# Optimization experiments

Hardware: AMD Instinct MI355X
Metric: run time of the kernel (lower is better)

The kernel has to match this reference:

```python
import math
import jax, jax.numpy as jnp
from jax import lax

D_MODEL = 1024
BATCH = 16
SEQ = 2048
DEPTH = 4

GRID_W = 64
CTX_LEN = 256
HEAD_DIM = 64
ROPE_BASE = 10000.0
EPS = 1e-6
Q_BLOCK = 128
N_MOD = 6
D_FF = 4 * D_MODEL
N_EVEN = (DEPTH + 1) // 2
N_ODD = DEPTH // 2

GQA_Q_HEADS = 12
GQA_KV_HEADS = 4
GQA_GROUP = GQA_Q_HEADS // GQA_KV_HEADS
GQA_Q_W = GQA_Q_HEADS * HEAD_DIM
GQA_KV_W = GQA_KV_HEADS * HEAD_DIM
SSM_WIDTH = 256
SSM_GROUP = 16
SSM_GROUPS = SSM_WIDTH // SSM_GROUP
SSM_STATE = 64
SSM_DT_MIN = 0.001
SSM_DT_MAX = 0.1
EVEN_IN_W = GQA_Q_W + 2 * GQA_KV_W + SSM_WIDTH
EVEN_MIX_W = GQA_Q_W + SSM_WIDTH

MLA_HEADS = 8
MLA_Q_RANK = 512
MLA_KV_RANK = 256
MLA_NOPE = 64
MLA_ROPE = 32
MLA_QK = MLA_NOPE + MLA_ROPE
MLA_V = 64
NA_HEADS = 8
NA_W = NA_HEADS * HEAD_DIM
NA_WIN_R = 8
NA_WIN_C = 16
ODD_IN_W = MLA_Q_RANK + MLA_KV_RANK + MLA_ROPE + 3 * NA_W
ODD_MIX_W = MLA_HEADS * MLA_V + NA_W


def rms_norm(x, g):
    xf = x.astype(jnp.float32)
    y = xf * lax.rsqrt(jnp.mean(jnp.square(xf), axis=-1, keepdims=True) + EPS)
    return (y * g.astype(jnp.float32)).astype(x.dtype)


def modulate(x, g, shift, scale):
    return rms_norm(x, g) * (1 + scale) + shift


def axial_rope_tables(n_tokens, rot_dim):
    t = jnp.arange(n_tokens)
    rows = (t // GRID_W).astype(jnp.float32)
    cols = (t % GRID_W).astype(jnp.float32)
    axis_dim = rot_dim // 2
    freqs = ROPE_BASE ** (-jnp.arange(0, axis_dim, 2, dtype=jnp.float32) / axis_dim)
    ang_r = rows[:, None] * freqs
    ang_c = cols[:, None] * freqs
    ang = jnp.concatenate([ang_r, ang_r, ang_c, ang_c], axis=-1)
    return jnp.cos(ang), jnp.sin(ang)


def apply_axial_rope(x, cos, sin):
    xf = x.astype(jnp.float32)
    x1, x2, x3, x4 = jnp.split(xf, 4, axis=-1)
    rot = jnp.concatenate([-x2, x1, -x4, x3], axis=-1)
    return (xf * cos[:, None, :] + rot * sin[:, None, :]).astype(x.dtype)


def blocked_attention(q, k, v, scale):
    b, n = q.shape[:2]
    nb = n // Q_BLOCK
    qb = jnp.swapaxes(q.reshape((b, nb, Q_BLOCK) + q.shape[2:]), 0, 1)

    def one_block(qblk):
        s = jnp.einsum('bqkgd,bskd->bkgqs', qblk, k, preferred_element_type=jnp.float32) * scale
        p = jax.nn.softmax(s, axis=-1).astype(v.dtype)
        return jnp.einsum('bkgqs,bskd->bqkgd', p, v)

    out = lax.map(one_block, qb)
    return jnp.swapaxes(out, 0, 1).reshape((b, n) + out.shape[3:])


def s5_discretize(lam_re, lam_im, log_dt, b_re, b_im):
    f32 = jnp.float32
    lam_re, lam_im = lam_re.astype(f32), lam_im.astype(f32)
    dt = jnp.exp(log_dt.astype(f32))[:, None]
    mag = jnp.exp(lam_re * dt)
    a_re = mag * jnp.cos(lam_im * dt)
    a_im = mag * jnp.sin(lam_im * dt)
    den = jnp.square(lam_re) + jnp.square(lam_im)
    f_re = ((a_re - 1.0) * lam_re + a_im * lam_im) / den
    f_im = (a_im * lam_re - (a_re - 1.0) * lam_im) / den
    b_re, b_im = b_re.astype(f32), b_im.astype(f32)
    bb_re = f_re[..., None] * b_re - f_im[..., None] * b_im
    bb_im = f_re[..., None] * b_im + f_im[..., None] * b_re
    return a_re, a_im, bb_re, bb_im


def _complex_affine_combine(e1, e2):
    a1r, a1i, b1r, b1i = e1
    a2r, a2i, b2r, b2i = e2
    return (a2r * a1r - a2i * a1i, a2r * a1i + a2i * a1r,
            a2r * b1r - a2i * b1i + b2r, a2r * b1i + a2i * b1r + b2i)


def s5_scan(u, a_re, a_im, bb_re, bb_im, h0=None):
    n = u.shape[1]
    bu_re = jnp.einsum('bngp,gsp->bngs', u, bb_re)
    bu_im = jnp.einsum('bngp,gsp->bngs', u, bb_im)
    shape = (1, n) + a_re.shape
    ar = jnp.broadcast_to(a_re, shape)
    ai = jnp.broadcast_to(a_im, shape)
    p_re, p_im, h_re, h_im = lax.associative_scan(_complex_affine_combine, (ar, ai, bu_re, bu_im), axis=1)
    if h0 is not None:
        h0_re, h0_im = h0[0][:, None], h0[1][:, None]
        h_re = h_re + p_re * h0_re - p_im * h0_im
        h_im = h_im + p_re * h0_im + p_im * h0_re
    return h_re, h_im


def s5_readout(h_re, h_im, c_re, c_im):
    return jnp.einsum('bngs,gps->bngp', h_re, c_re) - jnp.einsum('bngs,gps->bngp', h_im, c_im)


def maybe_flip(t, d):
    return t[:, ::-1] if d == 1 else t


def s5_mixer(u_lat, u_ctx, lam_re, lam_im, log_dt, b_re, b_im, c_re, c_im, d_skip, w_glu, b_glu, need_ctx):
    f32 = jnp.float32
    out_dtype = u_lat.dtype

    def grouped(u):
        return u.astype(f32).reshape(u.shape[:2] + (SSM_GROUPS, SSM_GROUP))

    ul, uc = grouped(u_lat), grouped(u_ctx)
    d_g = d_skip.astype(f32).reshape(SSM_GROUPS, SSM_GROUP)
    y_lat = d_g * ul
    y_ctx = d_g * uc if need_ctx else None
    for d in range(2):
        a_re, a_im, bb_re, bb_im = s5_discretize(lam_re[d], lam_im[d], log_dt[d], b_re[d], b_im[d])
        cr, ci = c_re[d].astype(f32), c_im[d].astype(f32)
        hc_re, hc_im = s5_scan(maybe_flip(uc, d), a_re, a_im, bb_re, bb_im)
        hl_re, hl_im = s5_scan(maybe_flip(ul, d), a_re, a_im, bb_re, bb_im, h0=(hc_re[:, -1], hc_im[:, -1]))
        y_lat = y_lat + maybe_flip(s5_readout(hl_re, hl_im, cr, ci), d)
        if need_ctx:
            y_ctx = y_ctx + maybe_flip(s5_readout(hc_re, hc_im, cr, ci), d)
    wg, bg = w_glu.astype(f32), b_glu.astype(f32)

    def glu(y):
        y = jax.nn.gelu(y.reshape(y.shape[:2] + (SSM_WIDTH,)))
        return (y * jax.nn.sigmoid(y @ wg + bg)).astype(out_dtype)

    return glu(y_lat), (glu(y_ctx) if need_ctx else None)


def even_mixer(h_lat, h_ctx, w_in, w_out, g_q, g_k, lam_re, lam_im, log_dt, b_re, b_im, c_re, c_im,
               d_skip, w_glu, b_glu, need_ctx):
    b, n, _ = h_lat.shape
    n_ctx = h_ctx.shape[1]
    cos, sin = axial_rope_tables(n, HEAD_DIM)
    cuts = [GQA_Q_W, GQA_Q_W + GQA_KV_W, GQA_Q_W + 2 * GQA_KV_W]

    def project(h):
        t = h.shape[:2]
        q, k, v, u = jnp.split(h @ w_in, cuts, axis=-1)
        q = rms_norm(q.reshape(t + (GQA_Q_HEADS, HEAD_DIM)), g_q)
        k = rms_norm(k.reshape(t + (GQA_KV_HEADS, HEAD_DIM)), g_k)
        v = v.reshape(t + (GQA_KV_HEADS, HEAD_DIM))
        return q, k, v, u

    def grouped_q(q):
        return q.reshape(q.shape[:2] + (GQA_KV_HEADS, GQA_GROUP, HEAD_DIM))

    q_l, k_l, v_l, u_l = project(h_lat)
    q_c, k_c, v_c, u_c = project(h_ctx)
    q_l = apply_axial_rope(q_l, cos, sin)
    k_l = apply_axial_rope(k_l, cos, sin)
    scale = HEAD_DIM ** -0.5
    att_l = blocked_attention(grouped_q(q_l), jnp.concatenate([k_c, k_l], axis=1),
                              jnp.concatenate([v_c, v_l], axis=1), scale).reshape(b, n, GQA_Q_W)
    ssm_l, ssm_c = s5_mixer(u_l, u_c, lam_re, lam_im, log_dt, b_re, b_im, c_re, c_im, d_skip, w_glu, b_glu, need_ctx)
    out_l = jnp.concatenate([att_l, ssm_l], axis=-1) @ w_out
    out_c = None
    if need_ctx:
        att_c = blocked_attention(grouped_q(q_c), k_c, v_c, scale).reshape(b, n_ctx, GQA_Q_W)
        out_c = jnp.concatenate([att_c, ssm_c], axis=-1) @ w_out
    return out_l, out_c


def neighbourhood_attention(q, k, v, k_ctx, v_ctx, rpb, rows):
    b, n, h, dh = q.shape
    wr = min(NA_WIN_R, rows)
    n_loc = wr * NA_WIN_C
    scale = dh ** -0.5
    kg = k.reshape(b, rows, GRID_W, h, dh)
    vg = v.reshape(b, rows, GRID_W, h, dh)
    qg = jnp.swapaxes(q.reshape(b, rows, GRID_W, h, dh), 0, 1)
    row_start = jnp.clip(jnp.arange(rows) - wr // 2, 0, rows - wr)
    q_col = jnp.arange(GRID_W)
    col_idx = jnp.clip(q_col - NA_WIN_C // 2, 0, GRID_W - NA_WIN_C)[:, None] + jnp.arange(NA_WIN_C)
    col_bias = rpb[:, :, col_idx - q_col[:, None] + (NA_WIN_C - 1)]

    def one_row(args):
        r, q_row = args
        rs = row_start[r]
        kw = lax.dynamic_slice_in_dim(kg, rs, wr, axis=1)[:, :, col_idx]
        vw = lax.dynamic_slice_in_dim(vg, rs, wr, axis=1)[:, :, col_idx]
        bias = jnp.transpose(col_bias[:, rs + jnp.arange(wr) - r + (NA_WIN_R - 1)], (0, 2, 1, 3))
        s_loc = jnp.einsum('bqhd,bjqchd->bhqjc', q_row, kw, preferred_element_type=jnp.float32) * scale + bias
        s_ctx = jnp.einsum('bqhd,bshd->bhqs', q_row, k_ctx, preferred_element_type=jnp.float32) * scale
        s = jnp.concatenate([s_loc.reshape(b, h, GRID_W, n_loc), s_ctx], axis=-1)
        p = jax.nn.softmax(s, axis=-1).astype(v.dtype)
        p_loc = p[..., :n_loc].reshape(b, h, GRID_W, wr, NA_WIN_C)
        return (jnp.einsum('bhqjc,bjqchd->bqhd', p_loc, vw)
                + jnp.einsum('bhqs,bshd->bqhd', p[..., n_loc:], v_ctx))

    out = lax.map(one_row, (jnp.arange(rows), qg))
    return jnp.swapaxes(out, 0, 1).reshape(b, n, h * dh)


def odd_mixer(h_lat, h_ctx, w_in, w_out, g_cq, g_ckv, w_uq, w_ukv, g_mq, g_mk, g_nq, g_nk, rpb, need_ctx):
    b, n, _ = h_lat.shape
    n_ctx = h_ctx.shape[1]
    rows = n // GRID_W
    cos, sin = axial_rope_tables(n, MLA_ROPE)
    c1 = MLA_Q_RANK
    c2 = c1 + MLA_KV_RANK
    c3 = c2 + MLA_ROPE
    cuts = [c1, c2, c3, c3 + NA_W, c3 + 2 * NA_W]

    def project(h):
        t = h.shape[:2]
        cq, ckv, kr, nq, nk, nv = jnp.split(h @ w_in, cuts, axis=-1)
        q = (rms_norm(cq, g_cq) @ w_uq).reshape(t + (MLA_HEADS, MLA_QK))
        kv = (rms_norm(ckv, g_ckv) @ w_ukv).reshape(t + (MLA_HEADS, MLA_NOPE + MLA_V))
        k = jnp.concatenate([kv[..., :MLA_NOPE],
                             jnp.broadcast_to(kr[:, :, None, :], t + (MLA_HEADS, MLA_ROPE))], axis=-1)
        mla = (rms_norm(q, g_mq), rms_norm(k, g_mk), kv[..., MLA_NOPE:])
        na = (rms_norm(nq.reshape(t + (NA_HEADS, HEAD_DIM)), g_nq),
              rms_norm(nk.reshape(t + (NA_HEADS, HEAD_DIM)), g_nk),
              nv.reshape(t + (NA_HEADS, HEAD_DIM)))
        return mla, na

    def rope_tail(t):
# ... rest of the reference not shown
```

## Files before the change

kernel.hip:

```cpp
#include <hip/hip_runtime.h>
#include <hip/hip_cooperative_groups.h>
#include <cstdio>
namespace cg = cooperative_groups;

typedef unsigned short u16;
using bf16x8 = __attribute__((ext_vector_type(8))) short;
using f32x16 = __attribute__((ext_vector_type(16))) float;
using f32x4 = __attribute__((ext_vector_type(4))) float;
typedef __attribute__((ext_vector_type(2))) __bf16 bf2_t;
using u32x4 = __attribute__((ext_vector_type(4))) unsigned;
#define DI __device__ __forceinline__
#define MFMA32(a, b, c) __builtin_amdgcn_mfma_f32_32x32x16_bf16((a), (b), (c), 0, 0, 0)
#define MFMA16(a, b, c) __builtin_amdgcn_mfma_f32_16x16x32_bf16((a), (b), (c), 0, 0, 0)

#ifndef DUP_MASK
#define DUP_MASK 0
#endif
#define DUPN(bit) (((DUP_MASK) >> (bit)) & 1 ? 2 : 1)
constexpr int NTHR = 256;
constexpr int NLAT = 32768, NTOK = 36864, SP = 2304;
constexpr float EPSF = 1e-6f;
constexpr float LOG2E = 1.4426950408889634f;
constexpr int SMEM_BYTES = 73728;
constexpr int CP = 132;

constexpr size_t SZ_EIN = 1536ull * 1024 * 2, SZ_SQ = 1024ull * 1024 * 2, SZ_OIN = 2432ull * 1024 * 2;
constexpr size_t SZ_UQ = 1024ull * 512 * 2, SZ_UKV = 1024ull * 256 * 2, SZ_GLU = 256ull * 256 * 2;
constexpr size_t OFF_EIN = 0;
constexpr size_t OFF_EOUT = OFF_EIN + 2 * SZ_EIN;
constexpr size_t OFF_OIN = OFF_EOUT + 2 * SZ_SQ;
constexpr size_t OFF_OOUT = OFF_OIN + 2 * SZ_OIN;
constexpr size_t OFF_UQ = OFF_OOUT + 2 * SZ_SQ;
constexpr size_t OFF_UKV = OFF_UQ + 2 * SZ_UQ;
constexpr size_t OFF_GLU = OFF_UKV + 2 * SZ_UKV;
constexpr size_t OFF_FF1 = OFF_GLU + 2 * SZ_GLU;
constexpr size_t OFF_FF2 = OFF_FF1 + 4096ull * 1024 * 2;
constexpr size_t OFF_MODV = OFF_FF2 + 4096ull * 1024 * 2;
constexpr size_t OFF_ROPE = OFF_MODV + 4ull * 17 * 6144 * 4;
constexpr size_t OFF_SA = OFF_ROPE + 16384;
constexpr size_t OFF_SAL = OFF_SA + 4096 * 8;
constexpr size_t OFF_SBB = OFF_SAL + 4096 * 8;
constexpr size_t OFF_BAR = OFF_SBB + 4096ull * 32 * 4;
constexpr size_t OFF_XC = OFF_BAR + 16384;
constexpr size_t OFF_ABUF = OFF_XC + 4096ull * 1024 * 4;
constexpr size_t OFF_R1 = OFF_ABUF + (size_t)NTOK * 1024 * 2;
constexpr size_t E_Q = OFF_R1;
constexpr size_t E_K = E_Q + 16ull * 12 * SP * 64 * 2;
constexpr size_t E_VT = E_K + 16ull * 4 * SP * 64 * 2;
constexpr size_t E_U = E_VT + 16ull * 4 * SP * 64 * 2;
constexpr size_t E_E = E_U + (size_t)NTOK * 256 * 4;
constexpr size_t E_YG = E_E + 16ull * 16 * 2 * 36 * 64 * 8;
constexpr size_t O_CQ = OFF_R1;
constexpr size_t O_CKV = O_CQ + (size_t)NTOK * 512 * 2;
constexpr size_t O_KR = O_CKV + (size_t)NTOK * 256 * 2;
constexpr size_t O_PS = O_KR + (size_t)NTOK * 32 * 4;
constexpr size_t O_NQ = O_PS + (size_t)NTOK * 8 * 4;
constexpr size_t O_NK = O_NQ + 16ull * 8 * SP * 64 * 2;
constexpr size_t O_NVT = O_NK + 16ull * 8 * SP * 64 * 2;
constexpr size_t O_MQ = O_NVT + 16ull * 8 * SP * 64 * 2;
constexpr size_t O_MK = O_MQ + 16ull * 8 * SP * 96 * 2;
constexpr size_t O_MVT = O_MK + 16ull * 8 * SP * 96 * 2;
constexpr size_t O_END = O_MVT + 16ull * 8 * SP * 64 * 2;
constexpr size_t OFF_H = OFF_R1;

struct P {
  const float *x, *c, *ctx, *c_ctx, *w_mod, *b_mod, *g_norm1, *g_norm2, *w_ff1, *w_ff2;
  const float *e_w_in, *e_w_out, *e_g_q, *e_g_k, *lam_re, *lam_im, *log_dt, *b_re, *b_im, *c_re, *c_im, *ssm_d, *w_glu, *b_glu;
  const float *o_w_in, *o_w_out, *g_cq, *g_ckv, *w_uq, *w_ukv, *g_mq, *g_mk, *g_nq, *g_nk, *rpb;
  float* out;
  char* ws;
};

DI unsigned pack2(float a, float b) { bf2_t v; v[0] = (__bf16)a; v[1] = (__bf16)b; return __builtin_bit_cast(unsigned, v); }
DI u16 f2bf(float a) { __bf16 v = (__bf16)a; return __builtin_bit_cast(u16, v); }
DI float bf2f(u16 v) { return __uint_as_float(((unsigned)v) << 16); }
#define GSYNC() do { for (int dd_ = 0; dd_ < DUPN(4); ++dd_) xcd_barrier(xb); } while (0)
DI int otid() { int t = threadIdx.x; asm volatile("" : "+v"(t)); return t; }
DI int tok_row(int b, int pos) { return pos < 256 ? NLAT + b * 256 + pos : b * 2048 + pos - 256; }


#define XB_TMO      128
#define XB_XCNT(j)  (256  + 64 * (j))
#define XB_XSUB(j)  (1280 + 64 * (j))
#define XB_XGEN(j)  (2304 + 64 * (j))
#define XB_TOP      3328
#define XB_TOPGEN   3392
#define XCD_BAR_WORDS 3456
#define XB_SPIN_CAP (1u << 22)
#define LAS __attribute__((address_space(3)))
DI unsigned xb_ld(unsigned* p) { return __hip_atomic_load(p, __ATOMIC_RELAXED, __HIP_MEMORY_SCOPE_AGENT); }
DI unsigned xb_add(unsigned* p, unsigned v) { return __hip_atomic_fetch_add(p, v, __ATOMIC_RELAXED, __HIP_MEMORY_SCOPE_AGENT); }
DI unsigned xb_xcc_id() { return (unsigned)__builtin_amdgcn_s_getreg((3 << 11) | 20) & 0xFu; }
#define XB_SPIN(cond, bar) do { unsigned _sp = 0; while (cond) { __builtin_amdgcn_s_sleep(1); \
    if ((++_sp & 255u) == 0u) { if (xb_ld(&(bar)[XB_TMO])) break; if (_sp > XB_SPIN_CAP) { atomicAdd(&(bar)[XB_TMO], 1u); break; } } } } while (0)
struct XcdBarrier { unsigned* bar; unsigned x; volatile LAS unsigned* st; };
DI XcdBarrier xcd_barrier_post(unsigned* bar, volatile LAS unsigned* st) {
  XcdBarrier b; b.bar = bar; b.x = xb_xcc_id(); b.st = st;
// ... 201 lines not shown
      float y3 = v[i].w * rstd * gg.w * (1.f + c4.w) + s4.w;
      uint2 o2; o2.x = pack2(y0, y1); o2.y = pack2(y2, y3);
      *(uint2*)(dst + (size_t)R * 1024 + col) = o2;
    }
  }
}

enum { EPI_EVEN_IN = 0, EPI_ODD_IN, EPI_UQ, EPI_UKV, EPI_GLU, EPI_RESID, EPI_RELU2 };

struct EpiArgs {
  int j;
  const float* gate;
  const float* src_lat; const float* src_ctx; float* dst_lat; float* dst_ctx;
};

DI void store16(u16* dst, const float* y) {
  uint4 a, b;
  a.x = pack2(y[0], y[1]); a.y = pack2(y[2], y[3]); a.z = pack2(y[4], y[5]); a.w = pack2(y[6], y[7]);
  b.x = pack2(y[8], y[9]); b.y = pack2(y[10], y[11]); b.z = pack2(y[12], y[13]); b.w = pack2(y[14], y[15]);
  *(uint4*)dst = a; *(uint4*)(dst + 8) = b;
}
DI void load16(const float* s, float* v) {
#pragma unroll
  for (int q = 0; q < 4; ++q) { float4 t = *(const float4*)(s + 4 * q); v[4 * q] = t.x; v[4 * q + 1] = t.y; v[4 * q + 2] = t.z; v[4 * q + 3] = t.w; }
}

DI void epi_head64(const P& p, const float* Cs, int b, int pos0, bool isctx, const float* __restrict__ g, bool rope,
                   u16* __restrict__ dstbase, int H, int head0) {
  const int tid = otid(), sub = tid & 7, hh = sub >> 2, jq = sub & 3;
  const float* rt = (const float*)(p.ws + OFF_ROPE);
#pragma unroll 1
  for (int pass = 0; pass < 4; ++pass) {
    const int row = pass * 32 + (tid >> 3);
    float v[16], pv[16];
    load16(Cs + row * CP + 16 * sub, v);
    float ss = 0.f;
#pragma unroll
    for (int i = 0; i < 16; ++i) ss += v[i] * v[i];
    ss += __shfl_xor(ss, 1); ss += __shfl_xor(ss, 2);
    const float rs = rsqrtf(ss * (1.f / 64.f) + EPSF);
#pragma unroll
    for (int i = 0; i < 16; ++i) v[i] = v[i] * rs * g[16 * jq + i];
    const int pos = pos0 + row;
    if (rope && !isctx) {
      load16(Cs + row * CP + 16 * (sub ^ 1), pv);
      const int lp = pos - 256;
      const int ti = (jq < 2) ? (lp >> 6) : (lp & 63);
      const float sgn = (jq & 1) ? 1.f : -1.f;
#pragma unroll
      for (int i = 0; i < 16; ++i) {
        float pn = pv[i] * rs * g[16 * (jq ^ 1) + i];
        float cs = rt[ti * 16 + i], sn = rt[1024 + ti * 16 + i];
        v[i] = v[i] * cs + sgn * pn * sn;
      }
    }
    store16(dstbase + (((size_t)b * H + head0 + hh) * SP + pos) * 64 + 16 * jq, v);
  }
}

DI void epi_vt(const float* Cs, int b, int pos0, u16* __restrict__ dstbase, int H, int head0, int c0, int ncols, float mul_unused) {
  const int tid = otid();
  const int cl = tid % ncols, tg = tid / ncols, ngrp = NTHR / ncols;
  const int col = c0 + cl;
  const int head = head0 + (cl >> 6), d = cl & 63;
  u16* drow = dstbase + (((size_t)b * H + head) * 64 + d) * SP + pos0;
  for (int tk = tg; tk < 16; tk += ngrp) {
    float y[8];
#pragma unroll
    for (int e = 0; e < 8; ++e) y[e] = Cs[(tk * 8 + e) * CP + col];
    uint4 a; a.x = pack2(y[0], y[1]); a.y = pack2(y[2], y[3]); a.z = pack2(y[4], y[5]); a.w = pack2(y[6], y[7]);
    *(uint4*)(drow + tk * 8) = a;
  }
}

template <int EPI>
DI void epilogue(const P& p, const EpiArgs& ea, float* Cs, int mtile, int ntile) {
  const int tid = otid();
  const int m0 = mtile * 128, n0 = ntile * 128;
  const bool isctx = m0 >= NLAT;
  const int b = isctx ? ((m0 - NLAT) >> 8) : (m0 >> 11);
  const int pos0 = isctx ? ((m0 - NLAT) & 255) : 256 + (m0 & 2047);
  const int mrow = isctx ? 16 : b;
  char* ws = p.ws;
  if (EPI == EPI_RESID || EPI == EPI_RELU2 || EPI == EPI_GLU) {
    const int c4 = (tid & 31) * 4;
    const int n = n0 + c4;
#pragma unroll 2
    for (int pass = 0; pass < 16; ++pass) {
      const int row = pass * 8 + (tid >> 5);
      const int R = m0 + row;
      float4 a = *(const float4*)(Cs + row * CP + c4);
      if (EPI == EPI_RESID) {
        const float* src = isctx ? ea.src_ctx + (size_t)(R - NLAT) * 1024 : ea.src_lat + (size_t)R * 1024;
        float* dst = isctx ? ea.dst_ctx + (size_t)(R - NLAT) * 1024 : ea.dst_lat + (size_t)R * 1024;
        float4 xv = *(const float4*)(src + n);
        float4 gv = *(const float4*)(ea.gate + (size_t)mrow * 6144 + n);
        float4 o; o.x = xv.x + gv.x * a.x; o.y = xv.y + gv.y * a.y; o.z = xv.z + gv.z * a.z; o.w = xv.w + gv.w * a.w;
        *(float4*)(dst + n) = o;
      } else if (EPI == EPI_RELU2) {
        float r0 = fmaxf(a.x, 0.f), r1 = fmaxf(a.y, 0.f), r2 = fmaxf(a.z, 0.f), r3 = fmaxf(a.w, 0.f);
        uint2 o; o.x = pack2(r0 * r0, r1 * r1); o.y = pack2(r2 * r2, r3 * r3);
        *(uint2*)((u16*)(ws + OFF_H) + (size_t)R * 4096 + n) = o;
      } else {
        const u16* yg = (const u16*)(ws + E_YG) + (size_t)R * 256 + n;
        uint2 yv = *(const uint2*)yg;
        float4 bg = *(const float4*)(p.b_glu + ea.j * 256 + n);
        float y0 = __uint_as_float(yv.x << 16), y1 = __uint_as_float(yv.x & 0xffff0000u);
        float y2 = __uint_as_float(yv.y << 16), y3 = __uint_as_float(yv.y & 0xffff0000u);
        float o0 = y0 / (1.f + __expf(-(a.x + bg.x))), o1 = y1 / (1.f + __expf(-(a.y + bg.y)));
        float o2 = y2 / (1.f + __expf(-(a.z + bg.z))), o3 = y3 / (1.f + __expf(-(a.w + bg.w)));
        uint2 o; o.x = pack2(o0, o1); o.y = pack2(o2, o3);
        *(uint2*)((u16*)(ws + OFF_ABUF) + (size_t)R * 1024 + 768 + n) = o;
      }
    }
  } else if (EPI == EPI_EVEN_IN) {
    if (ntile < 6) epi_head64(p, Cs, b, pos0, isctx, p.e_g_q + ea.j * 64, true, (u16*)(ws + E_Q), 12, ntile * 2);
    else if (ntile < 8) epi_head64(p, Cs, b, pos0, isctx, p.e_g_k + ea.j * 64, true, (u16*)(ws + E_K), 4, (ntile - 6) * 2);
    else if (ntile < 10) epi_vt(Cs, b, pos0, (u16*)(ws + E_VT), 4, (ntile - 8) * 2, 0, 128, 1.f);
    else {
      const int c4 = (tid & 31) * 4;
      float* U = (float*)(ws + E_U);
      for (int pass = 0; pass < 16; ++pass) {
        const int row = pass * 8 + (tid >> 5);
        *(float4*)(U + (size_t)(m0 + row) * 256 + (ntile - 10) * 128 + c4) = *(const float4*)(Cs + row * CP + c4);
      }
    }
  } else if (EPI == EPI_ODD_IN) {
    if (ntile < 6) {
      const int c4 = (tid & 31) * 4;
      float* PS = (float*)(ws + O_PS);
      for (int pass = 0; pass < 16; ++pass) {
        const int row = pass * 8 + (tid >> 5);
        const int R = m0 + row;
        float4 a = *(const float4*)(Cs + row * CP + c4);
        float ss = a.x * a.x + a.y * a.y + a.z * a.z + a.w * a.w;
#pragma unroll
        for (int o = 16; o >= 1; o >>= 1) ss += __shfl_xor(ss, o);
        if ((tid & 31) == 0) PS[(size_t)R * 8 + ntile] = ss;
        uint2 o; o.x = pack2(a.x, a.y); o.y = pack2(a.z, a.w);
        if (ntile < 4) *(uint2*)((u16*)(ws + O_CQ) + (size_t)R * 512 + n0 + c4) = o;
        else *(uint2*)((u16*)(ws + O_CKV) + (size_t)R * 256 + (n0 - 512) + c4) = o;
      }
    } else if (ntile < 10) epi_head64(p, Cs, b, pos0, isctx, p.g_nq + ea.j * 64, false, (u16*)(ws + O_NQ), 8, (ntile - 6) * 2);
    else if (ntile < 14) epi_head64(p, Cs, b, pos0, isctx, p.g_nk + ea.j * 64, false, (u16*)(ws + O_NK), 8, (ntile - 10) * 2);
    else if (ntile < 18) epi_vt(Cs, b, pos0, (u16*)(ws + O_NVT), 8, (ntile - 14) * 2, 0, 128, 1.f);
    else {
      float* KR = (float*)(ws + O_KR);
      const int c4 = (tid & 7) * 4;
      for (int pass = 0; pass < 4; ++pass) {
        const int row = pass * 32 + (tid >> 3);
        *(float4*)(KR + (size_t)(m0 + row) * 32 + c4) = *(const float4*)(Cs + row * CP + c4);
      }
    }
  } else if (EPI == EPI_UQ || EPI == EPI_UKV) {
    const int sub = tid & 7;
    const float* PS = (const float*)(ws + O_PS);
    const float* rt = (const float*)(ws + OFF_ROPE);
    const float* gm = (EPI == EPI_UQ ? p.g_mq : p.g_mk) + ea.j * 96;
    u16* dstb = (u16*)(ws + (EPI == EPI_UQ ? O_MQ : O_MK));
    const float* KR = (const float*)(ws + O_KR);
#pragma unroll 1
    for (int pass = 0; pass < 4; ++pass) {
      const int row = pass * 32 + (tid >> 3);
      const int R = m0 + row;
      float rstd;
      if (EPI == EPI_UQ) {
        float4 ps = *(const float4*)(PS + (size_t)R * 8);
        rstd = rsqrtf((ps.x + ps.y + ps.z + ps.w) * (1.f / 512.f) + EPSF);
      } else {
        float2 ps = *(const float2*)(PS + (size_t)R * 8 + 4);
        rstd = rsqrtf((ps.x + ps.y) * (1.f / 256.f) + EPSF);
      }
      float v[16];
      if (EPI == EPI_UQ) {
        load16(Cs + row * CP + 16 * sub, v);
#pragma unroll
        for (int i = 0; i < 16; ++i) v[i] *= rstd;
      } else {
        if (sub < 4) {
          load16(Cs + row * CP + 16 * sub, v);
#pragma unroll
          for (int i = 0; i < 16; ++i) v[i] *= rstd;
        } else if (sub < 6) {
          load16(KR + (size_t)R * 32 + 16 * (sub - 4), v);
        } else {
#pragma unroll
          for (int i = 0; i < 16; ++i) v[i] = 0.f;
        }
      }
      float ss = 0.f;
#pragma unroll
      for (int i = 0; i < 16; ++i) ss += v[i] * v[i];
      ss += __shfl_xor(ss, 1); ss += __shfl_xor(ss, 2); ss += __shfl_xor(ss, 4);
      const float rs = rsqrtf(ss * (1.f / 96.f) + EPSF);
      if (sub < 6) {
#pragma unroll
        for (int i = 0; i < 16; ++i) v[i] = v[i] * rs * gm[16 * sub + i];
        const int pos = pos0 + row;
        if (sub >= 4 && !isctx) {
          const int lp = pos - 256;
          const int ti = (sub == 4) ? (lp >> 6) : (lp & 63);
#pragma unroll
          for (int i = 0; i < 8; ++i) {
            float cs = rt[2048 + ti * 8 + i], sn = rt[2560 + ti * 8 + i];
            float x1 = v[i], x2 = v[i + 8];
            v[i] = x1 * cs - x2 * sn;
            v[i + 8] = x2 * cs + x1 * sn;
          }
        }
        store16(dstb + (((size_t)b * 8 + ntile) * SP + pos) * 96 + 16 * sub, v);
      }
    }
    if (EPI == EPI_UKV) {
      const int cl = tid & 63, tg = tid >> 6;
      u16* drow = (u16*)(ws + O_MVT) + (((size_t)b * 8 + ntile) * 64 + cl) * SP + pos0;
      for (int tk = tg; tk < 16; tk += 4) {
        float y[8];
#pragma unroll
        for (int e = 0; e < 8; ++e) {
          const int R = m0 + tk * 8 + e;
          float2 ps = *(const float2*)(PS + (size_t)R * 8 + 4);
          float rstd = rsqrtf((ps.x + ps.y) * (1.f / 256.f) + EPSF);
          y[e] = Cs[(tk * 8 + e) * CP + 64 + cl] * rstd;
        }
        uint4 a; a.x = pack2(y[0], y[1]); a.y = pack2(y[2], y[3]); a.z = pack2(y[4], y[5]); a.w = pack2(y[6], y[7]);
        *(uint4*)(drow + tk * 8) = a;
      }
    }
  }
}

template <int EPI>
DI void gemm_phase(const P& p, const u16* __restrict__ A, const u16* __restrict__ Bt, int K, int mt, int ntn, int band,
                           const EpiArgs& ea, char* smem) {
  const int tid = otid(), lane = tid & 63, w = tid >> 6, wm = w >> 1, wn = w & 1, r = lane & 31, h = lane >> 5;
  u16* As = (u16*)smem;
  u16* Bs = As + 2 * 9216;
  float* Cs = (float*)smem;
  const int total = mt * ntn;
  const int mper = mt >> 3;
  const int nk = K >> 6;
  const int lrow = tid >> 3, lkc = (tid & 7) * 8;
  for (int t = blockIdx.x; t < total; t += gridDim.x) {
    const int xcd = t & 7, L = t >> 3;
    const int bandsz = band * ntn;
    const int bi = L / bandsz, rr = L - bi * bandsz;
    const int full = (ntn >> 3) * (band * 8);
    int mi_, ni_;
    if (rr < full) { int ch = rr / (band * 8); int wv = rr - ch * (band * 8); mi_ = wv % band; ni_ = ch * 8 + wv / band; }
    else { int r2 = rr - full; mi_ = r2 % band; ni_ = (ntn >> 3) * 8 + r2 / band; }
    const int mtile = xcd * mper + bi * band + mi_;
    const int ntile = ni_;
    const u16* Ag = A + (size_t)(mtile * 128 + lrow) * K + lkc;
    const u16* Bg = Bt + (size_t)(ntile * 128 + lrow) * K + lkc;
    f32x16 acc[2][2];
#pragma unroll
    for (int a = 0; a < 2; ++a)
#pragma unroll
      for (int c = 0; c < 2; ++c)
#pragma unroll
        for (int i = 0; i < 16; ++i) acc[a][c][i] = 0.f;
    uint4 ra0_0, ra0_1, ra0_2, ra0_3, rb0_0, rb0_1, rb0_2, rb0_3, ra1_0, ra1_1, ra1_2, ra1_3, rb1_0, rb1_1, rb1_2, rb1_3;
#define G_LD1(S, i, kt_) ra##S##_##i = *(const uint4*)(Ag + (size_t)(32 * i) * K + (kt_) * 64); rb##S##_##i = *(const uint4*)(Bg + (size_t)(32 * i) * K + (kt_) * 64);
#define G_LOAD(S, kt_) { G_LD1(S, 0, kt_) G_LD1(S, 1, kt_) G_LD1(S, 2, kt_) G_LD1(S, 3, kt_) }
#define L_ST1(S, i, buf_) *(uint4*)(As + (buf_) * 9216 + (lrow + 32 * i) * 72 + lkc) = ra##S##_##i; *(uint4*)(Bs + (buf_) * 9216 + (lrow + 32 * i) * 72 + lkc) = rb##S##_##i;
#define L_STORE(S, buf_) { L_ST1(S, 0, buf_) L_ST1(S, 1, buf_) L_ST1(S, 2, buf_) L_ST1(S, 3, buf_) }
#define G_COMPUTE(buf_) { \
      const u16* as = As + (buf_) * 9216 + (wm * 64 + r) * 72 + h * 8; \
      const u16* bs = Bs + (buf_) * 9216 + (wn * 64 + r) * 72 + h * 8; \
      _Pragma("unroll") for (int kk = 0; kk < 4; ++kk) { \
        bf16x8 a0 = *(const bf16x8*)(as + kk * 16), a1 = *(const bf16x8*)(as + 32 * 72 + kk * 16); \
        bf16x8 b0 = *(const bf16x8*)(bs + kk * 16), b1 = *(const bf16x8*)(bs + 32 * 72 + kk * 16); \
        acc[0][0] = MFMA32(a0, b0, acc[0][0]); acc[0][1] = MFMA32(a0, b1, acc[0][1]); \
        acc[1][0] = MFMA32(a1, b0, acc[1][0]); acc[1][1] = MFMA32(a1, b1, acc[1][1]); } }
    G_LOAD(0, 0);
    G_LOAD(1, 1);
    L_STORE(0, 0);
    __syncthreads();
    for (int kt = 0; kt < nk; kt += 2) {
      if (kt + 2 < nk) { G_LOAD(0, kt + 2); }
      G_COMPUTE(0);
      L_STORE(1, 1);
      __syncthreads();
      if (kt + 3 < nk) { G_LOAD(1, kt + 3); }
      G_COMPUTE(1);
      if (kt + 2 < nk) { L_STORE(0, 0); }
      __syncthreads();
    }
#pragma unroll
    for (int a = 0; a < 2; ++a)
#pragma unroll
      for (int c = 0; c < 2; ++c)
#pragma unroll
        for (int i = 0; i < 16; ++i)
          Cs[(wm * 64 + a * 32 + (i & 3) + 8 * (i >> 2) + 4 * h) * CP + wn * 64 + c * 32 + r] = acc[a][c][i];
    __syncthreads();
    epilogue<EPI>(p, ea, Cs, mtile, ntile);
    __syncthreads();
  }
}

template <int DQK, bool NA>
DI void attn_phase(const u16* __restrict__ Q, const u16* __restrict__ Kb, const u16* __restrict__ Vt, int HQ, int HK,
                           float scale, u16* __restrict__ mix, int coloff, bool do_ctx, const float* __restrict__ rpb, char* smem) {
  constexpr int KP = DQK + 8;
  constexpr int NKK = DQK / 16;
  constexpr int KCH = DQK / 32;
  const int tid = otid(), lane = tid & 63, w = tid >> 6, r = lane & 31, h = lane >> 5;
  u16* Ks = (u16*)smem;
  u16* Vs = (u16*)(smem + 13312);
  float* rpbs = (float*)(smem + 22528);
  const int grp_heads = HQ / HK;
  const int nqb = 16 + (do_ctx ? 2 : 0);
  const int upg = grp_heads * nqb;
  const int total = 16 * HK * upg;
  const float sl2 = scale * LOG2E;
  for (int u = blockIdx.x; u < total; u += gridDim.x) {
    const int xcd = u & 7, L = u >> 3;
    const int grp = (L / upg) * 8 + xcd, wi = L % upg;
    const int b = grp / HK, hk = grp % HK;
    const int hq = hk * grp_heads + wi / nqb, qb = wi % nqb;
    const bool lat = qb < 16;
    const int qpos0 = lat ? 256 + 128 * qb : 128 * (qb - 16);
    int ntiles = lat ? 36 : 4;
    int rs0 = 0, rw = 0, rsw = 0;
    if (NA && lat) {
      int r0 = 2 * qb;
      rs0 = min(max(r0 - 4, 0), 24);
      int rs1 = min(max(r0 + 1 - 4, 0), 24);
      ntiles = 4 + (rs1 + 8 - rs0);
      rw = r0 + (w >> 1);
      rsw = min(max(rw - 4, 0), 24);
    }
    const int qpos = qpos0 + w * 32 + r;
    bf16x8 qf[NKK];
    {
      const u16* qp = Q + (((size_t)b * HQ + hq) * SP + qpos) * DQK + 8 * h;
#pragma unroll
      for (int kk = 0; kk < NKK; ++kk) qf[kk] = *(const bf16x8*)(qp + 16 * kk);
    }
    f32x16 o0, o1;
#pragma unroll
    for (int i = 0; i < 16; ++i) { o0[i] = 0.f; o1[i] = 0.f; }
    float m = -1e30f, l = 0.f;
    const u16* kbase = Kb + ((size_t)b * HK + hk) * SP * DQK;
    const u16* vbase = Vt + ((size_t)b * HK + hk) * 64 * SP;
    uint4 rk0, rk1, rk2 = make_uint4(0, 0, 0, 0), rv0, rv1;
#define KPOS_OF(i) ((NA && lat && (i) >= 4) ? 256 + 64 * (rs0 + (i) - 4) : 64 * (i))
#define ATT_GLOAD(kp) do { \
      rk0 = *(const uint4*)(kbase + (size_t)(kp) * DQK + tid * 8); \
      rk1 = *(const uint4*)(kbase + (size_t)(kp) * DQK + (tid + 256) * 8); \
      if (KCH > 2) rk2 = *(const uint4*)(kbase + (size_t)(kp) * DQK + (tid + 512) * 8); \
      rv0 = *(const uint4*)(vbase + (size_t)(tid >> 3) * SP + (kp) + (tid & 7) * 8); \
      rv1 = *(const uint4*)(vbase + (size_t)((tid >> 3) + 32) * SP + (kp) + (tid & 7) * 8); } while (0)
    { const int kp0 = KPOS_OF(0); ATT_GLOAD(kp0); }
    for (int ti = 0; ti < ntiles; ++ti) {
      __syncthreads();
      { int c = tid; *(uint4*)(Ks + (c / (DQK / 8)) * KP + (c % (DQK / 8)) * 8) = rk0; }
      { int c = tid + 256; *(uint4*)(Ks + (c / (DQK / 8)) * KP + (c % (DQK / 8)) * 8) = rk1; }
      if (KCH > 2) { int c = tid + 512; *(uint4*)(Ks + (c / (DQK / 8)) * KP + (c % (DQK / 8)) * 8) = rk2; }
      *(uint4*)(Vs + (tid >> 3) * 72 + (tid & 7) * 8) = rv0;
      *(uint4*)(Vs + ((tid >> 3) + 32) * 72 + (tid & 7) * 8) = rv1;
      if (NA && ti == 0) { for (int q = tid; q < 465; q += NTHR) rpbs[q] = rpb[hq * 465 + q]; }
      __syncthreads();
      if (ti + 1 < ntiles) { const int kp1 = KPOS_OF(ti + 1); ATT_GLOAD(kp1); }
      bool active = true;
      int jrow = 0;
      if (NA && lat && ti >= 4) { jrow = rs0 + ti - 4; active = (jrow >= rsw) && (jrow < rsw + 8); }
      if (active) {
        f32x16 s0, s1;
// ... 210 lines not shown
      }
      __builtin_amdgcn_wave_barrier();
    }
    __syncthreads();
#pragma unroll
    for (int i = 0; i < 8; ++i) {
      int idx = tid + 256 * i; int gi = idx >> 10, lt = (idx >> 4) & 63, pp = idx & 15;
      const char* w0 = smem + (2 * gi) * 12544; const char* w1 = smem + (2 * gi + 1) * 12544;
      const int gg = gp * 2 + gi;
      float y = ((const float*)(w0 + 8448))[lt * 16 + pp] + ((const float*)(w1 + 8448))[lt * 16 + pp]
              + p.ssm_d[j * 256 + 16 * gg + pp] * ((const float*)w0)[lt * 16 + pp];
      float t = 0.7978845608028654f * (y + 0.044715f * y * y * y);
      float ge = 0.5f * y * (1.f + tanhf(t));
      int row = tok_row(b, 64 * Pc + lt);
      YG[(size_t)row * 256 + 16 * gg + pp] = f2bf(ge);
    }
    __syncthreads();
  }
}

__global__ void __launch_bounds__(NTHR, 2) fwd_megakernel(P p) {
  __shared__ __attribute__((aligned(16))) char smem[SMEM_BYTES];
  cg::grid_group grid = cg::this_grid();
  char* ws = p.ws;
  float* XC = (float*)(ws + OFF_XC);
  u16* ABUF = (u16*)(ws + OFF_ABUF);
  const float* modv = (const float*)(ws + OFF_MODV);

  __shared__ uint4 xb_words;
  unsigned* barw = (unsigned*)(ws + OFF_BAR);
  if (threadIdx.x == 0) xb_words = make_uint4(0u, 0u, 0u, 0u);
  if (blockIdx.x == 0) { for (int i = threadIdx.x; i < XCD_BAR_WORDS; i += NTHR) barw[i] = 0u; }
  for (int dd = 0; dd < DUPN(3); ++dd) prologue(p, smem);
  grid.sync();
  XcdBarrier xb = xcd_barrier_post(barw, (volatile LAS unsigned*)&xb_words);

  for (int layer = 0; layer < 4; ++layer) {
    const int j = layer >> 1;
    const bool need_ctx = layer < 3;
    const float* xs_lat = layer == 0 ? p.x : p.out;
    const float* xs_ctx = layer == 0 ? p.ctx : XC;
    const float* modl = modv + (size_t)layer * 17 * 6144;
    EpiArgs ea;
    ea.j = j; ea.gate = modl + 2 * 1024; ea.src_lat = xs_lat; ea.src_ctx = xs_ctx; ea.dst_lat = p.out; ea.dst_ctx = XC;

    for (int dd = 0; dd < DUPN(3); ++dd) norm_phase(xs_lat, xs_ctx, p.g_norm1 + layer * 1024, modl, 0, 1, NTOK, ABUF);
    for (int dd = 0; dd < DUPN(3); ++dd) ff_convert(p, layer, smem);
    GSYNC();

    if ((layer & 1) == 0) {
      for (int dd = 0; dd < DUPN(0); ++dd) gemm_phase<EPI_EVEN_IN>(p, ABUF, (const u16*)(ws + OFF_EIN + j * SZ_EIN), 1024, 288, 12, 6, ea, smem);
      GSYNC();
      for (int dd = 0; dd < DUPN(2); ++dd) s5_pass1(p, j, smem);
      for (int dd = 0; dd < DUPN(1); ++dd) attn_phase<64, false>((const u16*)(ws + E_Q), (const u16*)(ws + E_K), (const u16*)(ws + E_VT), 12, 4, 0.125f, ABUF, 0, need_ctx, nullptr, smem);
      GSYNC();
      for (int dd = 0; dd < DUPN(2); ++dd) s5_pass2(p, j, smem);
      GSYNC();
      for (int dd = 0; dd < DUPN(0); ++dd) gemm_phase<EPI_GLU>(p, (const u16*)(ws + E_YG), (const u16*)(ws + OFF_GLU + j * SZ_GLU), 256, 288, 2, 6, ea, smem);
      GSYNC();
    } else {
      for (int dd = 0; dd < DUPN(0); ++dd) gemm_phase<EPI_ODD_IN>(p, ABUF, (const u16*)(ws + OFF_OIN + j * SZ_OIN), 1024, 288, 19, 6, ea, smem);
      GSYNC();
      for (int dd = 0; dd < DUPN(0); ++dd) gemm_phase<EPI_UQ>(p, (const u16*)(ws + O_CQ), (const u16*)(ws + OFF_UQ + j * SZ_UQ), 512, 288, 8, 6, ea, smem);
      for (int dd = 0; dd < DUPN(0); ++dd) gemm_phase<EPI_UKV>(p, (const u16*)(ws + O_CKV), (const u16*)(ws + OFF_UKV + j * SZ_UKV), 256, 288, 8, 6, ea, smem);
      for (int dd = 0; dd < DUPN(1); ++dd) attn_phase<64, true>((const u16*)(ws + O_NQ), (const u16*)(ws + O_NK), (const u16*)(ws + O_NVT), 8, 8, 0.125f, ABUF, 512, need_ctx,
                           p.rpb + (size_t)j * 8 * 465, smem);
      GSYNC();
      for (int dd = 0; dd < DUPN(1); ++dd) attn_phase<96, false>((const u16*)(ws + O_MQ), (const u16*)(ws + O_MK), (const u16*)(ws + O_MVT), 8, 8, 0.10206207261596577f, ABUF, 0,
                            need_ctx, nullptr, smem);
      GSYNC();
    }
    const int mt = need_ctx ? 288 : 256;
    const int band = need_ctx ? 6 : 8;
    gemm_phase<EPI_RESID>(p, ABUF, (const u16*)(ws + ((layer & 1) ? OFF_OOUT : OFF_EOUT) + j * SZ_SQ), 1024, mt, 8, band, ea, smem);
    GSYNC();
    for (int dd = 0; dd < DUPN(3); ++dd) norm_phase(p.out, XC, p.g_norm2 + layer * 1024, modl, 3, 4, need_ctx ? NTOK : NLAT, ABUF);
    GSYNC();
    for (int dd = 0; dd < DUPN(0); ++dd) gemm_phase<EPI_RELU2>(p, ABUF, (const u16*)(ws + OFF_FF1), 1024, mt, 32, band, ea, smem);
    GSYNC();
    ea.gate = modl + 5 * 1024; ea.src_lat = p.out; ea.src_ctx = XC;
    gemm_phase<EPI_RESID>(p, (const u16*)(ws + OFF_H), (const u16*)(ws + OFF_FF2), 4096, mt, 8, band, ea, smem);
    GSYNC();
  }
}

extern "C" void kernel_launch(void* const* d_in, const int* in_sizes, int n_in, void* d_out, int out_size, void* d_ws, size_t ws_size,
                              hipStream_t stream) {
  static int grid_blocks = 0;
  if (!grid_blocks) {
    int dev = 0, cus = 0, per_cu = 0;
    hipGetDevice(&dev);
    hipDeviceGetAttribute(&cus, hipDeviceAttributeMultiprocessorCount, dev);
    hipOccupancyMaxActiveBlocksPerMultiprocessor(&per_cu, fwd_megakernel, NTHR, 0);
    if (per_cu > 2) per_cu = 2;
    if (per_cu < 1) per_cu = 1;
    grid_blocks = cus * per_cu;
    grid_blocks &= ~7;
  }
  P p{};
  const float** f = (const float**)&p;
  for (int i = 0; i < 35; ++i) f[i] = (const float*)d_in[i];
  p.out = (float*)d_out;
  p.ws = (char*)d_ws;
  void* args[] = {&p};
  hipError_t e = hipLaunchCooperativeKernel((void*)fwd_megakernel, dim3(grid_blocks), dim3(NTHR), args, 0, stream);
  if (e != hipSuccess) fprintf(stderr, "cooperative launch failed: %s (grid %d)\n", hipGetErrorString(e), grid_blocks);
}
```

Baseline: 8.875 ms.

## Deepen GEMM prefetch to three register stages and interleave LDS stores with MFMAs

The GEMM main loop moves from a two-deep register prefetch to three rotating register stages, with one barrier per k-step instead of two. The LDS fragment reads, MFMAs and stores into the next buffer are interleaved and fenced with sched_barrier so memory traffic overlaps the matrix math. The residual epilogue now loads all 16 source rows up front and hoists the gate load out of the loop. The extra register stages raise register pressure and may cut occupancy. A GPROBE-gated extra GEMM is added for timing experiments but is off by default.

```diff
diff --git a/kernel.hip b/kernel.hip
--- a/kernel.hip
+++ b/kernel.hip
@@ -13,6 +13,9 @@
 #define MFMA32(a, b, c) __builtin_amdgcn_mfma_f32_32x32x16_bf16((a), (b), (c), 0, 0, 0)
 #define MFMA16(a, b, c) __builtin_amdgcn_mfma_f32_16x16x32_bf16((a), (b), (c), 0, 0, 0)
 
+#ifndef GPROBE
+#define GPROBE -1
+#endif
 #ifndef DUP_MASK
 #define DUP_MASK 0
 #endif
@@ -380,22 +383,32 @@
   const int pos0 = isctx ? ((m0 - NLAT) & 255) : 256 + (m0 & 2047);
   const int mrow = isctx ? 16 : b;
   char* ws = p.ws;
-  if (EPI == EPI_RESID || EPI == EPI_RELU2 || EPI == EPI_GLU) {
+  if (EPI == EPI_RESID) {
     const int c4 = (tid & 31) * 4;
     const int n = n0 + c4;
-#pragma unroll 2
+    const int R0 = m0 + (tid >> 5);
+    const float* src = (isctx ? ea.src_ctx + (size_t)(R0 - NLAT) * 1024 : ea.src_lat + (size_t)R0 * 1024) + n;
+    float* dst = (isctx ? ea.dst_ctx + (size_t)(R0 - NLAT) * 1024 : ea.dst_lat + (size_t)R0 * 1024) + n;
+    const float4 gv = *(const float4*)(ea.gate + (size_t)mrow * 6144 + n);
+    float4 xv[16];
+#pragma unroll
+    for (int pass = 0; pass < 16; ++pass) xv[pass] = *(const float4*)(src + (size_t)pass * 8 * 1024);
+#pragma unroll
+    for (int pass = 0; pass < 16; ++pass) {
+      const int row = pass * 8 + (tid >> 5);
+      float4 a = *(const float4*)(Cs + row * CP + c4);
+      float4 o; o.x = xv[pass].x + gv.x * a.x; o.y = xv[pass].y + gv.y * a.y; o.z = xv[pass].z + gv.z * a.z; o.w = xv[pass].w + gv.w * a.w;
+      *(float4*)(dst + (size_t)pass * 8 * 1024) = o;
+    }
+  } else if (EPI == EPI_RELU2 || EPI == EPI_GLU) {
+    const int c4 = (tid & 31) * 4;
+    const int n = n0 + c4;
+#pragma unroll 4
     for (int pass = 0; pass < 16; ++pass) {
       const int row = pass * 8 + (tid >> 5);
       const int R = m0 + row;
       float4 a = *(const float4*)(Cs + row * CP + c4);
-      if (EPI == EPI_RESID) {
-        const float* src = isctx ? ea.src_ctx + (size_t)(R - NLAT) * 1024 : ea.src_lat + (size_t)R * 1024;
-        float* dst = isctx ? ea.dst_ctx + (size_t)(R - NLAT) * 1024 : ea.dst_lat + (size_t)R * 1024;
-        float4 xv = *(const float4*)(src + n);
-        float4 gv = *(const float4*)(ea.gate + (size_t)mrow * 6144 + n);
-        float4 o; o.x = xv.x + gv.x * a.x; o.y = xv.y + gv.y * a.y; o.z = xv.z + gv.z * a.z; o.w = xv.w + gv.w * a.w;
-        *(float4*)(dst + n) = o;
-      } else if (EPI == EPI_RELU2) {
+      if (EPI == EPI_RELU2) {
         float r0 = fmaxf(a.x, 0.f), r1 = fmaxf(a.y, 0.f), r2 = fmaxf(a.z, 0.f), r3 = fmaxf(a.w, 0.f);
         uint2 o; o.x = pack2(r0 * r0, r1 * r1); o.y = pack2(r2 * r2, r3 * r3);
         *(uint2*)((u16*)(ws + OFF_H) + (size_t)R * 4096 + n) = o;
@@ -528,7 +541,7 @@
   }
 }
 
-template <int EPI>
+template <int EPI, int PROBE = 0>
 DI void gemm_phase(const P& p, const u16* __restrict__ A, const u16* __restrict__ Bt, int K, int mt, int ntn, int band,
                            const EpiArgs& ea, char* smem) {
   const int tid = otid(), lane = tid & 63, w = tid >> 6, wm = w >> 1, wn = w & 1, r = lane & 31, h = lane >> 5;
@@ -559,6 +572,7 @@
 #pragma unroll
         for (int i = 0; i < 16; ++i) acc[a][c][i] = 0.f;
     uint4 ra0_0, ra0_1, ra0_2, ra0_3, rb0_0, rb0_1, rb0_2, rb0_3, ra1_0, ra1_1, ra1_2, ra1_3, rb1_0, rb1_1, rb1_2, rb1_3;
+    uint4 ra2_0, ra2_1, ra2_2, ra2_3, rb2_0, rb2_1, rb2_2, rb2_3;
 #define G_LD1(S, i, kt_) ra##S##_##i = *(const uint4*)(Ag + (size_t)(32 * i) * K + (kt_) * 64); rb##S##_##i = *(const uint4*)(Bg + (size_t)(32 * i) * K + (kt_) * 64);
 #define G_LOAD(S, kt_) { G_LD1(S, 0, kt_) G_LD1(S, 1, kt_) G_LD1(S, 2, kt_) G_LD1(S, 3, kt_) }
 #define L_ST1(S, i, buf_) *(uint4*)(As + (buf_) * 9216 + (lrow + 32 * i) * 72 + lkc) = ra##S##_##i; *(uint4*)(Bs + (buf_) * 9216 + (lrow + 32 * i) * 72 + lkc) = rb##S##_##i;
@@ -571,19 +585,49 @@
         bf16x8 b0 = *(const bf16x8*)(bs + kk * 16), b1 = *(const bf16x8*)(bs + 32 * 72 + kk * 16); \
         acc[0][0] = MFMA32(a0, b0, acc[0][0]); acc[0][1] = MFMA32(a0, b1, acc[0][1]); \
         acc[1][0] = MFMA32(a1, b0, acc[1][0]); acc[1][1] = MFMA32(a1, b1, acc[1][1]); } }
+#define LDFRAG(P_, kk) P_##a0 = *(const bf16x8*)(as_ + (kk) * 16); P_##a1 = *(const bf16x8*)(as_ + 32 * 72 + (kk) * 16); \
+                       P_##b0 = *(const bf16x8*)(bs_ + (kk) * 16); P_##b1 = *(const bf16x8*)(bs_ + 32 * 72 + (kk) * 16);
+#define MFMA4(P_) acc[0][0] = MFMA32(P_##a0, P_##b0, acc[0][0]); acc[0][1] = MFMA32(P_##a0, P_##b1, acc[0][1]); \
+                  acc[1][0] = MFMA32(P_##a1, P_##b0, acc[1][0]); acc[1][1] = MFMA32(P_##a1, P_##b1, acc[1][1]);
+#define G_PIPE(buf_, SNEXT, nbuf_, dost_) { \
+      const u16* as_ = As + (buf_) * 9216 + (wm * 64 + r) * 72 + h * 8; \
+      const u16* bs_ = Bs + (buf_) * 9216 + (wn * 64 + r) * 72 + h * 8; \
+      bf16x8 f_a0, f_a1, f_b0, f_b1, g_a0, g_a1, g_b0, g_b1; \
+      LDFRAG(f_, 0) \
+      LDFRAG(g_, 1) \
+      __builtin_amdgcn_sched_barrier(0); \
+      MFMA4(f_) if (dost_) { L_ST1(SNEXT, 0, nbuf_) } \
+      __builtin_amdgcn_sched_barrier(0); \
+      LDFRAG(f_, 2) \
+      MFMA4(g_) if (dost_) { L_ST1(SNEXT, 1, nbuf_) } \
+      __builtin_amdgcn_sched_barrier(0); \
+      LDFRAG(g_, 3) \
+      MFMA4(f_) if (dost_) { L_ST1(SNEXT, 2, nbuf_) } \
+      __builtin_amdgcn_sched_barrier(0); \
+      MFMA4(g_) if (dost_) { L_ST1(SNEXT, 3, nbuf_) } }
+#define G_COMPUTE_NOLDS() { \
+      _Pragma("unroll") for (int kk = 0; kk < 4; ++kk) { \
+        acc[0][0] = MFMA32(pa0, pb0, acc[0][0]); acc[0][1] = MFMA32(pa0, pb1, acc[0][1]); \
+        acc[1][0] = MFMA32(pa1, pb0, acc[1][0]); acc[1][1] = MFMA32(pa1, pb1, acc[1][1]); } }
+    bf16x8 pa0 = *(const bf16x8*)(As + r * 72 + h * 8), pa1 = *(const bf16x8*)(As + (32 + r) * 72 + h * 8);
+    bf16x8 pb0 = *(const bf16x8*)(Bs + r * 72 + h * 8), pb1 = *(const bf16x8*)(Bs + (32 + r) * 72 + h * 8);
+    (void)pa0; (void)pa1; (void)pb0; (void)pb1;
     G_LOAD(0, 0);
     G_LOAD(1, 1);
+    if (nk > 2) { G_LOAD(2, 2); }
     L_STORE(0, 0);
     __syncthreads();
-    for (int kt = 0; kt < nk; kt += 2) {
-      if (kt + 2 < nk) { G_LOAD(0, kt + 2); }
-      G_COMPUTE(0);
-      L_STORE(1, 1);
-      __syncthreads();
-      if (kt + 3 < nk) { G_LOAD(1, kt + 3); }
-      G_COMPUTE(1);
-      if (kt + 2 < nk) { L_STORE(0, 0); }
-      __syncthreads();
+#define G_STEP(SCUR, SNEXT, kt_) { \
+      const int kq_ = (kt_); \
+      if (PROBE < 1 && kq_ + 3 < nk) { G_LOAD(SCUR, kq_ + 3); } \
+      if (PROBE == 0) { const bool st_ = kq_ + 1 < nk; G_PIPE(kq_ & 1, SNEXT, (kq_ + 1) & 1, st_) } \
+      else { if (PROBE < 3) { G_COMPUTE(kq_ & 1); } else { G_COMPUTE_NOLDS(); } \
+      if (PROBE < 2 && kq_ + 1 < nk) { L_STORE(SNEXT, (kq_ + 1) & 1); } } \
+      __syncthreads(); }
+    for (int kt = 0; kt < nk; kt += 3) {
+      G_STEP(0, 1, kt);
+      if (kt + 1 < nk) G_STEP(1, 2, kt + 1);
+      if (kt + 2 < nk) G_STEP(2, 0, kt + 2);
     }
 #pragma unroll
     for (int a = 0; a < 2; ++a)
@@ -960,6 +1004,10 @@
     gemm_phase<EPI_RESID>(p, (const u16*)(ws + OFF_H), (const u16*)(ws + OFF_FF2), 4096, mt, 8, band, ea, smem);
     GSYNC();
   }
+  if (GPROBE >= 0) {
+    EpiArgs ed{}; ed.j = 0;
+    gemm_phase<EPI_RELU2, (GPROBE < 0 ? 0 : GPROBE)>(p, (const u16*)(ws + OFF_ABUF), (const u16*)(ws + OFF_FF1), 1024, 288, 32, 6, ed, smem);
+  }
 }
 
 extern "C" void kernel_launch(void* const* d_in, const int* in_sizes, int n_in, void* d_out, int out_size, void* d_ws, size_t ws_size,
```

Measured after the change: 8.802 ms. Within noise of the previous version (-0.8%).
